# Kernel optimization log

Hardware: AMD Instinct MI355X
Metric: run time of the kernel (lower is better)

Reference implementation:

```python
"""Hybrid autoregressive decoder trunk of DEPTH layers (Hymba-style parallel head groups).

Each layer, with adaLN shift/scale/gate taken from a per-sequence conditioning vector c:
  x += 1/2 * g1 * SwiGLU(mod1(RMSNorm(x)))                       # macaron half-step FFN
  x += g2 * W_out [ DiffAttn heads | S5 SSM groups ](mod2(RMSNorm(x)))  # parallel head groups
  x += 1/2 * g3 * SwiGLU(mod3(RMSNorm(x)))                       # macaron half-step FFN
The attention and SSM head groups read one combined input projection, and their outputs are
concatenated into one output projection. Differential attention uses QK-norm and a T5
relative-position bias table shared by all layers. Everything is causal.
Inputs: x (BATCH, SEQ, D_MODEL) float32, c (BATCH, D_MODEL) float32, plus parameters.
Output: (BATCH, SEQ, D_MODEL).
"""
import math
import jax, jax.numpy as jnp
from jax import lax

D_MODEL = 2048
BATCH = 1
SEQ = 8192
DEPTH = 2

MIX_WIDTH = D_MODEL
ATT_WIDTH = MIX_WIDTH // 2
SSM_WIDTH = MIX_WIDTH - ATT_WIDTH
DIFF_HEAD_DIM = 64
V_HEAD_DIM = 2 * DIFF_HEAD_DIM
N_ATT_HEADS = ATT_WIDTH // V_HEAD_DIM
SSM_GROUP = 16
N_SSM_GROUPS = SSM_WIDTH // SSM_GROUP
SSM_STATE = 64
IN_WIDTH = 3 * ATT_WIDTH + SSM_WIDTH
D_FF = 256 * ((8 * D_MODEL // 3 + 255) // 256)
N_BUCKETS = 32
MAX_DISTANCE = 128
Q_BLOCK = 128
N_COND = 9
NORM_EPS = 1e-6
SUBLN_EPS = 1e-5
NEG_INF = -1e30


def rms_norm(x, g, eps=NORM_EPS):
    xf = x.astype(jnp.float32)
    y = xf * lax.rsqrt(jnp.mean(xf * xf, axis=-1, keepdims=True) + eps)
    return (y * g.astype(jnp.float32)).astype(x.dtype)


def modulate(h, shift, scale):
    return h * (1.0 + scale[:, None, :]) + shift[:, None, :]


def swiglu(h, w_gate, w_up, w_down):
    return (jax.nn.silu(h @ w_gate) * (h @ w_up)) @ w_down


def t5_causal_buckets(dist):
    max_exact = N_BUCKETS // 2
    d = jnp.maximum(dist, 1).astype(jnp.float32)
    large = max_exact + (jnp.log(d / max_exact) / math.log(MAX_DISTANCE / max_exact)
                         * (N_BUCKETS - max_exact)).astype(jnp.int32)
    large = jnp.minimum(large, N_BUCKETS - 1)
    return jnp.where(dist < max_exact, dist, large)


def diff_attention(q, k, v, bias_dist, lam):
    b, L = q.shape[0], q.shape[1]
    nb = L // Q_BLOCK
    scale = DIFF_HEAD_DIM ** -0.5
    k_pos = jnp.arange(L)
    q_blocks = q.reshape(b, nb, Q_BLOCK, N_ATT_HEADS, 2, DIFF_HEAD_DIM).transpose(1, 0, 2, 3, 4, 5)

    def one_block(args):
        q_blk, idx = args
        q_pos = idx * Q_BLOCK + jnp.arange(Q_BLOCK)
        dist = q_pos[:, None] - k_pos[None, :]
        s = jnp.einsum('bqhme,bkhme->bhmqk', q_blk, k).astype(jnp.float32) * scale
        bias = bias_dist[jnp.clip(dist, 0, L - 1)].transpose(2, 0, 1)
        s = jnp.where(dist >= 0, s + bias[None, :, None], NEG_INF)
        p = jax.nn.softmax(s, axis=-1)
        a = p[:, :, 0] - lam * p[:, :, 1]
        return jnp.einsum('bhqk,bkhd->bqhd', a.astype(v.dtype), v)

    o = lax.map(one_block, (q_blocks, jnp.arange(nb)))
    return o.transpose(1, 0, 2, 3, 4).reshape(b, L, N_ATT_HEADS, V_HEAD_DIM)


def ssm_combine(e1, e2):
    a1, b1 = e1
    a2, b2 = e2
    return a1 * a2, a2 * b1 + b2


def s5_ssm(u, lam_re, lam_im, log_step, b_re, b_im, c_re, c_im, d):
    f32 = jnp.float32
    uf = u.astype(f32)
    lam = lax.complex(jnp.minimum(lam_re.astype(f32), -1e-4), lam_im.astype(f32))
    step = jnp.exp(log_step.astype(f32))[:, None]
    lam_bar = jnp.exp(lam * step)
    b_bar = ((lam_bar - 1.0) / lam)[:, :, None] * lax.complex(b_re.astype(f32), b_im.astype(f32))
    bu = jnp.einsum('blgh,gph->blgp', uf.astype(jnp.complex64), b_bar)
    a = jnp.broadcast_to(lam_bar, bu.shape)
    _, states = lax.associative_scan(ssm_combine, (a, bu), axis=1)
    cm = lax.complex(c_re.astype(f32), c_im.astype(f32))
    y = jnp.einsum('blgp,ghp->blgh', states, cm).real + d.astype(f32) * uf
    return y.astype(u.dtype)


def hybrid_mixer(h, bias_dist, layer_idx, w_in, w_out, q_norm_g, k_norm_g,
                 lq1, lk1, lq2, lk2, subln_g,
                 lam_re, lam_im, log_step, b_re, b_im, c_re, c_im, d, glu_w, glu_b):
    b, L = h.shape[0], h.shape[1]
    proj = h @ w_in
    q, k, v, u = jnp.split(proj, [ATT_WIDTH, 2 * ATT_WIDTH, 3 * ATT_WIDTH], axis=-1)
    q = rms_norm(q.reshape(b, L, N_ATT_HEADS, 2, DIFF_HEAD_DIM), q_norm_g)
    k = rms_norm(k.reshape(b, L, N_ATT_HEADS, 2, DIFF_HEAD_DIM), k_norm_g)
    v = v.reshape(b, L, N_ATT_HEADS, V_HEAD_DIM)
    lam_init = 0.8 - 0.6 * math.exp(-0.3 * layer_idx)
    f32 = jnp.float32
    lam = (jnp.exp(jnp.sum(lq1.astype(f32) * lk1.astype(f32)))
           - jnp.exp(jnp.sum(lq2.astype(f32) * lk2.astype(f32))) + lam_init)
    att = diff_attention(q, k, v, bias_dist, lam)
    att = (rms_norm(att, subln_g, SUBLN_EPS) * (1.0 - lam_init)).reshape(b, L, ATT_WIDTH)
    y = s5_ssm(u.reshape(b, L, N_SSM_GROUPS, SSM_GROUP), lam_re, lam_im, log_step,
               b_re, b_im, c_re, c_im, d)
    y = jax.nn.gelu(y.reshape(b, L, SSM_WIDTH))
    y = y * jax.nn.sigmoid(y @ glu_w + glu_b)
    return jnp.concatenate([att, y], axis=-1) @ w_out


def setup_inputs(seed: int = 0) -> dict:
    key = jax.random.key(seed)
    ks = jax.random.split(key, 32)
    f32 = jnp.float32

    def nrm(k, shape, scale):
        return jax.random.normal(k, shape, f32) * scale

    P, G, Hc = SSM_STATE, N_SSM_GROUPS, SSM_GROUP
    lam_im0 = math.pi * jnp.arange(P, dtype=f32)
    return {
        'x': nrm(ks[0], (BATCH, SEQ, D_MODEL), 1.0),
        'c': nrm(ks[1], (BATCH, D_MODEL), 1.0),
        'rel_bias': nrm(ks[2], (N_BUCKETS, N_ATT_HEADS), 0.5),
        'ada_w': nrm(ks[3], (DEPTH, D_MODEL, N_COND * D_MODEL), D_MODEL ** -0.5),
        'ada_b': nrm(ks[4], (DEPTH, N_COND * D_MODEL), 0.02),
        'norm_g': 1.0 + nrm(ks[5], (DEPTH, 3, D_MODEL), 0.02),
        'ffn1_w_gate': nrm(ks[6], (DEPTH, D_MODEL, D_FF), D_MODEL ** -0.5),
        'ffn1_w_up': nrm(ks[7], (DEPTH, D_MODEL, D_FF), D_MODEL ** -0.5),
        'ffn1_w_down': nrm(ks[8], (DEPTH, D_FF, D_MODEL), D_FF ** -0.5),
        'ffn2_w_gate': nrm(ks[9], (DEPTH, D_MODEL, D_FF), D_MODEL ** -0.5),
        'ffn2_w_up': nrm(ks[10], (DEPTH, D_MODEL, D_FF), D_MODEL ** -0.5),
        'ffn2_w_down': nrm(ks[11], (DEPTH, D_FF, D_MODEL), D_FF ** -0.5),
        'w_in': nrm(ks[12], (DEPTH, D_MODEL, IN_WIDTH), D_MODEL ** -0.5),
        'w_out': nrm(ks[13], (DEPTH, MIX_WIDTH, D_MODEL), MIX_WIDTH ** -0.5),
        'q_norm_g': 1.0 + nrm(ks[14], (DEPTH, DIFF_HEAD_DIM), 0.02),
        'k_norm_g': 1.0 + nrm(ks[15], (DEPTH, DIFF_HEAD_DIM), 0.02),
        'lambda_q1': nrm(ks[16], (DEPTH, DIFF_HEAD_DIM), 0.1),
        'lambda_k1': nrm(ks[17], (DEPTH, DIFF_HEAD_DIM), 0.1),
        'lambda_q2': nrm(ks[18], (DEPTH, DIFF_HEAD_DIM), 0.1),
        'lambda_k2': nrm(ks[19], (DEPTH, DIFF_HEAD_DIM), 0.1),
        'subln_g': 1.0 + nrm(ks[20], (DEPTH, V_HEAD_DIM), 0.02),
        'ssm_lambda_re': -0.5 + nrm(ks[21], (DEPTH, G, P), 0.01),
        'ssm_lambda_im': lam_im0 + nrm(ks[22], (DEPTH, G, P), 0.01),
        'ssm_log_step': jax.random.uniform(ks[23], (DEPTH, G), f32,
                                           math.log(1e-3), math.log(1e-1)),
        'ssm_b_re': nrm(ks[24], (DEPTH, G, P, Hc), (2.0 * Hc) ** -0.5),
        'ssm_b_im': nrm(ks[25], (DEPTH, G, P, Hc), (2.0 * Hc) ** -0.5),
        'ssm_c_re': nrm(ks[26], (DEPTH, G, Hc, P), (2.0 * P) ** -0.5),
        'ssm_c_im': nrm(ks[27], (DEPTH, G, Hc, P), (2.0 * P) ** -0.5),
        'ssm_d': nrm(ks[28], (DEPTH, G, Hc), 1.0),
        'ssm_glu_w': nrm(ks[29], (DEPTH, SSM_WIDTH, SSM_WIDTH), SSM_WIDTH ** -0.5),
        'ssm_glu_b': nrm(ks[30], (DEPTH, SSM_WIDTH), 0.02),
    }


def reference(x, c, rel_bias, ada_w, ada_b, norm_g,
              ffn1_w_gate, ffn1_w_up, ffn1_w_down, ffn2_w_gate, ffn2_w_up, ffn2_w_down,
              w_in, w_out, q_norm_g, k_norm_g, lambda_q1, lambda_k1, lambda_q2, lambda_k2,
              subln_g, ssm_lambda_re, ssm_lambda_im, ssm_log_step,
              ssm_b_re, ssm_b_im, ssm_c_re, ssm_c_im, ssm_d, ssm_glu_w, ssm_glu_b):
    L = x.shape[1]
    bias_dist = rel_bias.astype(jnp.float32)[t5_causal_buckets(jnp.arange(L, dtype=jnp.int32))]
    cond = jax.nn.silu(c)
    for i in range(DEPTH):
        mod = cond @ ada_w[i] + ada_b[i]
        sh1, sc1, g1, sh2, sc2, g2, sh3, sc3, g3 = jnp.split(mod, N_COND, axis=-1)
        h = modulate(rms_norm(x, norm_g[i, 0]), sh1, sc1)
        x = x + 0.5 * g1[:, None, :] * swiglu(h, ffn1_w_gate[i], ffn1_w_up[i], ffn1_w_down[i])
        h = modulate(rms_norm(x, norm_g[i, 1]), sh2, sc2)
        m = hybrid_mixer(h, bias_dist, i, w_in[i], w_out[i], q_norm_g[i], k_norm_g[i],
                         lambda_q1[i], lambda_k1[i], lambda_q2[i], lambda_k2[i], subln_g[i],
                         ssm_lambda_re[i], ssm_lambda_im[i], ssm_log_step[i],
                         ssm_b_re[i], ssm_b_im[i], ssm_c_re[i], ssm_c_im[i], ssm_d[i],
                         ssm_glu_w[i], ssm_glu_b[i])
        x = x + g2[:, None, :] * m
        h = modulate(rms_norm(x, norm_g[i, 2]), sh3, sc3)
        x = x + 0.5 * g3[:, None, :] * swiglu(h, ffn2_w_gate[i], ffn2_w_up[i], ffn2_w_down[i])
    return x
```

## Files before the change

### kernel.hip

```cpp
#include <hip/hip_runtime.h>
#include <hip/hip_cooperative_groups.h>
#include <cstdio>
#include <cstdint>
namespace cg = cooperative_groups;
#ifndef MK_ONE_LAUNCH
#define MK_ONE_LAUNCH 1
#endif
namespace pg8 {
#define PG8_LAS __attribute__((address_space(3)))
typedef unsigned short bf16_t;
typedef short bf16x8 __attribute__((ext_vector_type(8)));
typedef float f32x4 __attribute__((ext_vector_type(4)));
typedef unsigned u32x4 __attribute__((ext_vector_type(4)));
constexpr int BM = 256, BK = 64, HALF = 128, HTB = HALF * BK * 2  , STAGE_BYTES = 8 * HTB, NXCD = 8, WGM = 8;

__host__ __device__ __forceinline__ int lds_byte(int r, int c) { const int st = (r >> 4) * 2 + (c >> 5), rr = r & 15, cc = c & 31, ob = rr * 64 + cc * 2; return st * 1024 + (ob ^ (((ob >> 9) & 1) << 5)); }
__host__ __device__ __forceinline__ void stage_rc(int b, int& R, int& C) { const int st = b / 1024, sb = b % 1024, swz = sb ^ (((sb >> 9) & 1) << 5); R = (st >> 1) * 16 + swz / 64; C = (st & 1) * 32 + (swz % 64) / 2; }
__host__ __device__ __forceinline__ int perm32(int rho) { const int n = rho >> 4, i = rho & 15; return 8 * (i >> 2) + 4 * n + (i & 3); }

struct Unit { int pm, pn; };
struct Gemm { const bf16_t* A; const bf16_t* Bt; int M, N, K; };

struct StaticOrder {
    int nM, nN, nwg, G, c;
    __host__ __device__ void init(int M, int N, int G_, int c_) { nM = M / BM; nN = N / BM; nwg = nM * nN; G = G_; c = c_; }
    __host__ __device__ bool next(int i, Unit& u) const {
        const long L = (long)i * G + c; if (L >= nwg) return false;
        int wgid = (int)L; { const int q = nwg / NXCD, r = nwg % NXCD, xcd = wgid % NXCD, off = wgid / NXCD; wgid = (xcd < r ? xcd * (q + 1) : r * (q + 1) + (xcd - r) * q) + off; }
        const int nig = WGM * nN, gid = wgid / nig, fm = gid * WGM, gsz = (nM - fm) < WGM ? (nM - fm) : WGM;
        u.pm = fm + ((wgid % nig) % gsz); u.pn = (wgid % nig) / gsz; return true;
    }
    __device__ __forceinline__ void a_ready(const Unit&) const {}
    __device__ __forceinline__ void done(const Unit&) const {}
};

__device__ __forceinline__ unsigned cvt_pk_bf16(float lo, float hi) { unsigned r; asm volatile("v_cvt_pk_bf16_f32 %0, %1, %2" : "=v"(r) : "v"(lo), "v"(hi)); return r; }
typedef float f32x2 __attribute__((ext_vector_type(2)));
__device__ __forceinline__ float sigmoid_f(float v) { return __builtin_amdgcn_rcpf(1.0f + __builtin_amdgcn_exp2f(-1.4426950408889634f * v)); }
struct EpiSwiGlu {
    static constexpr bool PERM = true, AFTER_DRAIN = false;
    bf16_t* O; int ldc;
    __device__ __forceinline__ void operator()(const f32x4 (&acc)[2][2][4][2], const Unit& u, int wr, int wc, int fr, int fq) const {
        const int row0 = u.pm * BM + wr * 64 + fr, col0 = u.pn * HALF + wc * 32 + 8 * fq;
#pragma unroll
        for (int ai = 0; ai < 2; ++ai)
#pragma unroll
            for (int m = 0; m < 4; ++m) { bf16_t* rowp = O + (size_t)(row0 + ai * HALF + m * 16) * ldc + col0;
                const f32x4 g0 = acc[ai][0][m][0], g1 = acc[ai][0][m][1], u0 = acc[ai][1][m][0], u1 = acc[ai][1][m][1];
                float v[8];
#pragma unroll
                for (int i = 0; i < 4; ++i) { v[i] = g0[i] * sigmoid_f(g0[i]) * u0[i]; v[4 + i] = g1[i] * sigmoid_f(g1[i]) * u1[i]; }
                u32x4 w; w.x = cvt_pk_bf16(v[0], v[1]); w.y = cvt_pk_bf16(v[2], v[3]); w.z = cvt_pk_bf16(v[4], v[5]); w.w = cvt_pk_bf16(v[6], v[7]);
                *(u32x4*)rowp = w; }
    }
};
struct EpiResGate {
    static constexpr bool PERM = false, AFTER_DRAIN = false;
    const float* xin; float* xout; const float* gate; float coef; int ldc;
    __device__ __forceinline__ void operator()(const f32x4 (&acc)[2][2][4][2], const Unit& u, int wr, int wc, int fr, int fq) const {
        const int row0 = u.pm * BM + wr * 64 + fr, col0 = u.pn * BM + wc * 32 + 4 * fq;
        f32x4 gv[2][2];
#pragma unroll
        for (int bj = 0; bj < 2; ++bj)
#pragma unroll
            for (int n = 0; n < 2; ++n) gv[bj][n] = *(const f32x4*)(gate + col0 + bj * HALF + n * 16) * coef;
#pragma unroll
        for (int ai = 0; ai < 2; ++ai)
#pragma unroll
            for (int m = 0; m < 4; ++m) { const size_t off = (size_t)(row0 + ai * HALF + m * 16) * ldc + col0;
#pragma unroll
                for (int bj = 0; bj < 2; ++bj)
#pragma unroll
                    for (int n = 0; n < 2; ++n) { const f32x4 xi = *(const f32x4*)(xin + off + bj * HALF + n * 16);
                        *(f32x4*)(xout + off + bj * HALF + n * 16) = xi + gv[bj][n] * acc[ai][bj][m][n]; }
                if (m & 1) asm volatile("" ::: "memory"); }
    }
};
struct EpiWin {
    static constexpr bool PERM = true, AFTER_DRAIN = false;
    bf16_t *Q, *K, *V, *U; const float *qg, *kg; float qscale;
    __device__ __forceinline__ void operator()(const f32x4 (&acc)[2][2][4][2], const Unit& u, int wr, int wc, int fr, int fq) const {
        const int sec = u.pn >> 2, tile = u.pn & 3; const int row0 = u.pm * BM + wr * 64 + fr;
        if (sec < 2) {
            const float* gn = sec == 0 ? qg : kg; const float sc = sec == 0 ? qscale : 1.0f;
            bf16_t* base = sec == 0 ? Q : K;
            f32x4 gv[2][2];
#pragma unroll
            for (int bj = 0; bj < 2; ++bj)
#pragma unroll
// ... 445 lines not shown
__device__ __forceinline__ float wave_sum(float v) {
#pragma unroll
    for (int o = 1; o < 64; o <<= 1) v += __shfl_xor(v, o);
    return v;
}

#define RLX_AGENT __ATOMIC_RELAXED, __HIP_MEMORY_SCOPE_AGENT
constexpr int CW_BAR = 65536;
constexpr int MISC_OFF = LDS_BYTES - 64;
#define XB_TMO      128
#define XB_XCNT(j)  (256  + 64 * (j))
#define XB_XSUB(j)  (1280 + 64 * (j))
#define XB_XGEN(j)  (2304 + 64 * (j))
#define XB_TOP      3328
#define XB_TOPGEN   3392
#define XCD_BAR_WORDS 3456
#define XB_SPIN_CAP (1u << 18)

__device__ __forceinline__ unsigned xb_ld(unsigned* p)              { return __hip_atomic_load(p, __ATOMIC_RELAXED, __HIP_MEMORY_SCOPE_AGENT); }
__device__ __forceinline__ unsigned xb_add(unsigned* p, unsigned v) { return __hip_atomic_fetch_add(p, v, __ATOMIC_RELAXED, __HIP_MEMORY_SCOPE_AGENT); }
__device__ __forceinline__ unsigned xb_xcc_id() { return (unsigned)__builtin_amdgcn_s_getreg((3 << 11) | 20) & 0xFu; }
#define XB_SPIN(cond, bar) do { unsigned _sp = 0; while (cond) { __builtin_amdgcn_s_sleep(1); \
    if ((++_sp & 255u) == 0u) { if (xb_ld(&(bar)[XB_TMO])) break; if (_sp > XB_SPIN_CAP) { atomicAdd(&(bar)[XB_TMO], 1u); break; } } } } while (0)

struct XcdBarrier {
    unsigned* bar; unsigned x;
    volatile LAS unsigned* st;
};

__device__ __forceinline__ XcdBarrier xcd_barrier_post(unsigned* bar, volatile LAS unsigned* st) {
    XcdBarrier b; b.bar = bar; b.x = xb_xcc_id(); b.st = st;
    if (threadIdx.x == 0) (void)xb_add(&bar[XB_XCNT(b.x)], 1u);
    return b;
}
__device__ __forceinline__ void xcd_barrier_complete(unsigned* bar, unsigned x, unsigned& nloc, unsigned& nx) {
    const unsigned G = gridDim.x * gridDim.y * gridDim.z;
    unsigned sum, cnt, mine, sp = 0u;
    for (;;) {
        sum = 0u; cnt = 0u; mine = 0u;
#pragma unroll
        for (unsigned j = 0; j < 16; ++j) { const unsigned c = xb_ld(&bar[XB_XCNT(j)]); sum += c; cnt += (c > 0u) ? 1u : 0u; mine = (j == x) ? c : mine; }
        if (sum == G) break;
        __builtin_amdgcn_s_sleep(1);
        if ((++sp & 255u) == 0u) { if (xb_ld(&bar[XB_TMO])) break; if (sp > XB_SPIN_CAP) { atomicAdd(&bar[XB_TMO], 1u); break; } }
    }
    nloc = mine > 0u ? mine : 1u; nx = cnt > 0u ? cnt : 1u;
}

__device__ __forceinline__ void xcd_barrier(const XcdBarrier& b) {
    asm volatile("s_waitcnt vmcnt(0)" ::: "memory");
    __syncthreads();
    if (threadIdx.x == 0) {
        unsigned* bar = b.bar;
        __builtin_amdgcn_s_waitcnt(0);
        unsigned nloc = b.st[0], nx = b.st[1];
        if (nloc == 0u) { xcd_barrier_complete(bar, b.x, nloc, nx); b.st[0] = nloc; b.st[1] = nx; }
        const unsigned old = xb_add(&bar[XB_XSUB(b.x)], 1u);
        const unsigned gen = old / nloc;
        if (old + 1u == (gen + 1u) * nloc) {
            __builtin_amdgcn_fence(__ATOMIC_RELEASE, "agent");
            asm volatile("s_waitcnt vmcnt(0)" ::: "memory");
            const unsigned og = xb_add(&bar[XB_TOP], 1u);
            const unsigned tg = og / nx;
            if (og + 1u == (tg + 1u) * nx) xb_add(&bar[XB_TOPGEN], 1u);
            else XB_SPIN(xb_ld(&bar[XB_TOPGEN]) == tg, bar);
            __builtin_amdgcn_fence(__ATOMIC_ACQUIRE, "agent");
            xb_add(&bar[XB_XGEN(b.x)], 1u);
            asm volatile("s_waitcnt vmcnt(0)" ::: "memory");
        } else {
            XB_SPIN(xb_ld(&bar[XB_XGEN(b.x)]) == gen, bar);
            __builtin_amdgcn_fence(__ATOMIC_ACQUIRE, "agent");
            asm volatile("s_waitcnt vmcnt(0)" ::: "memory");
        }
    }
    __syncthreads();
}

struct Frame {
    LAS unsigned char* lds;
    int tid, lane, wave, vcu, G;
};
__device__ __forceinline__ Frame frame_opaque(const Frame& F0) { Frame F = F0; asm volatile("" : "+v"(F.tid)); F.lane = F.tid & 63; return F; }

__device__ __forceinline__ void p0_transpose_item(const float* W, int K, int N, bf16* WT, int k0, int n0, int drow0, LAS float* scr, int lane) {
#pragma unroll 8
    for (int i = 0; i < 32; ++i) { const int kk = 2 * i + (lane >> 5); scr[kk * 33 + (lane & 31)] = W[(size_t)(k0 + kk) * N + n0 + (lane & 31)]; }
    LDS_WAIT(); asm volatile("" ::: "memory");
    const int c = lane & 7;
#pragma unroll
    for (int j = 0; j < 4; ++j) { const int n = (lane >> 3) + 8 * j; const LAS float* s = scr + (8 * c) * 33 + n;
        v4u o; o.x = pk2(s[0 * 33], s[1 * 33]); o.y = pk2(s[2 * 33], s[3 * 33]); o.z = pk2(s[4 * 33], s[5 * 33]); o.w = pk2(s[6 * 33], s[7 * 33]);
        *(v4u*)(WT + (size_t)(drow0 + n) * K + k0 + 8 * c) = o; }
    LDS_WAIT(); asm volatile("" ::: "memory");
}
__device__ __forceinline__ void p0_matrix_item(const float* W, int K, int N, bf16* WT, int mode, int item, LAS float* scr, int lane) {
    const int nblk = N / 32, kb = item / nblk, nb = item % nblk, k0 = 64 * kb, n0 = 32 * nb;
    int drow0 = n0;
    if (mode == 1 || mode == 2) drow0 = (n0 >> 7) * 256 + (mode - 1) * 128 + (n0 & 127);
    else if (mode == 3 && n0 < 2048) { const int pn = n0 >> 8, cc = n0 & 255; drow0 = pn * 256 + ((cc >> 5) & 1) * 128 + (cc >> 6) * 32; }
    p0_transpose_item(W, K, N, WT, k0, n0, drow0, scr, lane);
}
struct In { const float* p[31]; };
__device__ __forceinline__ const float* inp(int i) { const float* const __attribute__((address_space(4)))* t = (const float* const __attribute__((address_space(4)))*)__builtin_amdgcn_kernarg_segment_ptr(); asm volatile("" : "+s"(t)); return t[i]; }
__device__ __forceinline__ int t5_bucket(int d) {
    if (d < 16) return d;
    int b = 16; b += d >= 19; b += d >= 21; b += d >= 24; b += d >= 27; b += d >= 31; b += d >= 35; b += d >= 40; b += d >= 46; b += d >= 52; b += d >= 59; b += d >= 67; b += d >= 77; b += d >= 87; b += d >= 99; b += d >= 113;
    return b;
}
__device__ __forceinline__ void p0_prologue(const Frame& F0, unsigned char* ws) { const Frame F = frame_opaque(F0);
    LAS float* scr = (LAS float*)(F.lds + F.wave * 16384);
    const int gw = F.vcu * NWAVES + F.wave, NGW = F.G * NWAVES;
    if (blockIdx.x == 0) { float* bd = (float*)(ws + WS_BIASD); const float* rb = inp(2);
        for (int i = F.tid; i < 1024; i += NWAVES * 64) { const int h = i >> 7, d = i & 127; bd[i] = (rb[t5_bucket(d) * 8 + h] - rb[31 * 8 + h]) * LOG2E; } }
    { float* mod = (float*)(ws + WS_CTL); const float* cvec = inp(1);
      for (int it = gw; it < 144 * 16; it += NGW) { const int cb = it % 144, kc = it / 144, layer = cb / 72, col = (cb % 72) * 256 + F.lane * 4;
          const float* W = inp(3) + ((size_t)layer * DM + kc * 128) * (NCOND * DM) + col;
          f32x4 acc = (f32x4){0.f, 0.f, 0.f, 0.f}; if (kc == 0) acc = *(const f32x4*)(inp(4) + layer * (NCOND * DM) + col);
#pragma unroll 8
          for (int kk = 0; kk < 128; ++kk) { const float cv = cvec[kc * 128 + kk]; const float sv = cv * pg8::sigmoid_f(cv); acc += sv * *(const f32x4*)(W + (size_t)kk * (NCOND * DM)); }
          float* dst = mod + layer * (NCOND * DM) + col; atomicAdd(dst, acc[0]); atomicAdd(dst + 1, acc[1]); atomicAdd(dst + 2, acc[2]); atomicAdd(dst + 3, acc[3]); } }
    constexpr int I_F = (DM / 64) * (DFF / 32), I_IN = (DM / 64) * (INW / 32), I_OUT = (DM / 64) * (DM / 32), I_GLU = (SW / 64) * (SW / 32);
    constexpr int PER_LAYER = 6 * I_F + I_IN + I_OUT + I_GLU;
    for (int it = gw; it < DEPTH * PER_LAYER; it += NGW) {
        const int li = it / PER_LAYER; int r = it % PER_LAYER;
        const size_t fo = (size_t)li * DM * DFF;
        bf16* wgu1 = (bf16*)(ws + WS_WGU) + (size_t)(li * 2 + 0) * 2 * DFF * DM; bf16* wgu2 = (bf16*)(ws + WS_WGU) + (size_t)(li * 2 + 1) * 2 * DFF * DM;
        bf16* wd1 = (bf16*)(ws + WS_WD) + (size_t)(li * 2 + 0) * DM * DFF; bf16* wd2 = (bf16*)(ws + WS_WD) + (size_t)(li * 2 + 1) * DM * DFF;
        if (r < I_F) { p0_matrix_item(inp(6) + fo, DM, DFF, wgu1, 1, r, scr, F.lane); continue; } r -= I_F;
        if (r < I_F) { p0_matrix_item(inp(7) + fo, DM, DFF, wgu1, 2, r, scr, F.lane); continue; } r -= I_F;
        if (r < I_F) { p0_matrix_item(inp(8) + fo, DFF, DM, wd1, 0, r, scr, F.lane); continue; } r -= I_F;
        if (r < I_F) { p0_matrix_item(inp(9) + fo, DM, DFF, wgu2, 1, r, scr, F.lane); continue; } r -= I_F;
        if (r < I_F) { p0_matrix_item(inp(10) + fo, DM, DFF, wgu2, 2, r, scr, F.lane); continue; } r -= I_F;
        if (r < I_F) { p0_matrix_item(inp(11) + fo, DFF, DM, wd2, 0, r, scr, F.lane); continue; } r -= I_F;
        if (r < I_IN) { p0_matrix_item(inp(12) + (size_t)li * DM * INW, DM, INW, (bf16*)(ws + WS_WIN) + (size_t)li * INW * DM, 3, r, scr, F.lane); continue; } r -= I_IN;
        if (r < I_OUT) { p0_matrix_item(inp(13) + (size_t)li * DM * DM, DM, DM, (bf16*)(ws + WS_WOUT) + (size_t)li * DM * DM, 0, r, scr, F.lane); continue; } r -= I_OUT;
        p0_matrix_item(inp(29) + (size_t)li * SW * SW, SW, SW, (bf16*)(ws + WS_WGLU) + (size_t)li * SW * SW, 0, r, scr, F.lane);
    }
}

__device__ __forceinline__ void norm_phase(const Frame& F0, const float* xin, const float* gnorm, const float* shift, const float* scale, bf16* H) { const Frame F = frame_opaque(F0);
    const int gw = F.vcu * NWAVES + F.wave, NGW = F.G * NWAVES;
    f32x4 gam[8], sh[8];
#pragma unroll
    for (int j = 0; j < 8; ++j) { const int idx = 4 * F.lane + 256 * j; gam[j] = *(const f32x4*)(gnorm + idx) * (1.0f + *(const f32x4*)(scale + idx)); sh[j] = *(const f32x4*)(shift + idx); }
    for (int m = gw; m < SEQ; m += NGW) {
        const f32x4* xr = (const f32x4*)(xin + (size_t)m * DM) + F.lane;
        f32x4 v[8]; float s = 0.f;
#pragma unroll
        for (int j = 0; j < 8; ++j) { v[j] = xr[64 * j]; s += (v[j].x * v[j].x + v[j].y * v[j].y) + (v[j].z * v[j].z + v[j].w * v[j].w); }
        const float rstd = __builtin_amdgcn_rsqf(wave_sum(s) * (1.0f / DM) + 1e-6f);
        v2u* o8 = (v2u*)(H + (size_t)m * DM) + F.lane;
#pragma unroll
        for (int j = 0; j < 8; ++j) { const f32x4 y = v[j] * rstd * gam[j] + sh[j]; v2u w; w.x = pk2(y.x, y.y); w.y = pk2(y.z, y.w); o8[64 * j] = w; }
    }
}

__device__ __forceinline__ void combine_phase(const Frame& F0, const bf16* OP, bf16* CAT, const float* lq1, const float* lk1, const float* lq2, const float* lk2, const float* subg, float lam_init) { const Frame F = frame_opaque(F0);
    const int gw = F.vcu * NWAVES + F.wave, NGW = F.G * NWAVES;
    const float lam = expf(wave_sum(lq1[F.lane] * lk1[F.lane])) - expf(wave_sum(lq2[F.lane] * lk2[F.lane])) + lam_init;
    const int h = F.lane >> 3, j0 = (F.lane & 7) * 16;
    float gs[16];
#pragma unroll
    for (int i = 0; i < 16; ++i) gs[i] = subg[j0 + i] * (1.0f - lam_init);
    for (int m = gw; m < SEQ; m += NGW) {
        const bf16* p1 = OP + (size_t)m * 2048 + (2 * h) * 128 + j0; const bf16* p2 = p1 + 128;
        const v4u a0 = *(const v4u*)p1, a1 = *(const v4u*)(p1 + 8), b0 = *(const v4u*)p2, b1 = *(const v4u*)(p2 + 8);
        float o[16];
#pragma unroll
        for (int i = 0; i < 4; ++i) { o[2 * i] = pg8::bf_lo(a0[i]) - lam * pg8::bf_lo(b0[i]); o[2 * i + 1] = pg8::bf_hi(a0[i]) - lam * pg8::bf_hi(b0[i]);
                                      o[8 + 2 * i] = pg8::bf_lo(a1[i]) - lam * pg8::bf_lo(b1[i]); o[8 + 2 * i + 1] = pg8::bf_hi(a1[i]) - lam * pg8::bf_hi(b1[i]); }
        float ss = 0.f;
#pragma unroll
        for (int i = 0; i < 16; ++i) ss += o[i] * o[i];
        ss += __shfl_xor(ss, 1); ss += __shfl_xor(ss, 2); ss += __shfl_xor(ss, 4);
        const float r = __builtin_amdgcn_rsqf(ss * (1.0f / 128.0f) + 1e-5f);
        v4u w0, w1;
#pragma unroll
        for (int i = 0; i < 4; ++i) { w0[i] = pk2(o[2 * i] * r * gs[2 * i], o[2 * i + 1] * r * gs[2 * i + 1]); w1[i] = pk2(o[8 + 2 * i] * r * gs[8 + 2 * i], o[8 + 2 * i + 1] * r * gs[8 + 2 * i + 1]); }
        bf16* q = CAT + (size_t)m * 2048 + h * 128 + j0; *(v4u*)q = w0; *(v4u*)(q + 8) = w1;
    }
}

struct SsmP { const float *lam_re, *lam_im, *log_step, *b_re, *b_im, *c_re, *c_im, *dv; };
__device__ __forceinline__ void cexp_s(float lr, float li, float s, float& er, float& ei) {
    const float m = expf(lr * s);
    double tr = (double)li * (double)s * 0.15915494309189535; tr -= floor(tr);
    const float a = (float)(tr * 6.283185307179586);
    float sn, cs; sincosf(a, &sn, &cs); er = m * cs; ei = m * sn;
}
__device__ __forceinline__ void ssm_lam(const SsmP& P, int g, int p, float& lr, float& li, float& step) {
    lr = fminf(P.lam_re[g * NP + p], -1e-4f); li = P.lam_im[g * NP + p]; step = expf(P.log_step[g]);
}
__device__ __forceinline__ void ssm_bfrag(const SsmP& P, int g, int lane, bf16x8 (&bfr)[8]) {
    const int q = lane >> 4, ci = lane & 15, hb = 8 * (q & 1);
#pragma unroll
    for (int pb = 0; pb < 4; ++pb) { const int p = 16 * pb + ci; float lr, li, step, ar, ai; ssm_lam(P, g, p, lr, li, step); cexp_s(lr, li, step, ar, ai);
        const float nr = ar - 1.0f, ni = ai, den = 1.0f / (lr * lr + li * li); const float cr = (nr * lr + ni * li) * den, cim = (ni * lr - nr * li) * den;
        const float* br = P.b_re + ((size_t)g * NP + p) * HC + hb; const float* bi = P.b_im + ((size_t)g * NP + p) * HC + hb;
        const f32x4 r0 = *(const f32x4*)br, r1 = *(const f32x4*)(br + 4), i0 = *(const f32x4*)bi, i1 = *(const f32x4*)(bi + 4);
        const f32x4 re0 = cr * r0 - cim * i0, re1 = cr * r1 - cim * i1, im0 = cr * i0 + cim * r0, im1 = cr * i1 + cim * r1;
        v4u wr_, wi_; wr_.x = pk2(re0[0], re0[1]); wr_.y = pk2(re0[2], re0[3]); wr_.z = pk2(re1[0], re1[1]); wr_.w = pk2(re1[2], re1[3]);
        wi_.x = pk2(im0[0], im0[1]); wi_.y = pk2(im0[2], im0[3]); wi_.z = pk2(im1[0], im1[1]); wi_.w = pk2(im1[2], im1[3]);
        if (q >= 2) { wr_ = (v4u){0u, 0u, 0u, 0u}; wi_ = (v4u){0u, 0u, 0u, 0u}; }
        bfr[pb] = __builtin_bit_cast(bf16x8, wr_); bfr[4 + pb] = __builtin_bit_cast(bf16x8, wi_); }
}
constexpr int BU_STRIDE = 132, XB_STRIDE = 136;
__device__ __forceinline__ void ssm_bu_to_lds(bf16x8 af, const bf16x8 (&bfr)[8], LAS float* bu, int lane) {
    const int q = lane >> 4, ci = lane & 15;
#pragma unroll
    for (int nb = 0; nb < 8; ++nb) { const f32x4 d = __builtin_amdgcn_mfma_f32_16x16x32_bf16(af, bfr[nb], (f32x4){0.f, 0.f, 0.f, 0.f}, 0, 0, 0);
#pragma unroll
        for (int r = 0; r < 4; ++r) bu[(4 * q + r) * BU_STRIDE + 16 * nb + ci] = d[r]; }
}
__device__ __forceinline__ bf16x8 ssm_load_u(const bf16* U, int g, int t, int q) {
    bf16x8 af = (bf16x8){0, 0, 0, 0, 0, 0, 0, 0};
    if (q < 2) af = *(const bf16x8*)(U + (size_t)t * SW + g * HC + 8 * q);
    return af;
}
__device__ __forceinline__ void ssm_pass1(const Frame& F0, const SsmP& P, const bf16* U, float* XEND) { const Frame F = frame_opaque(F0);
    const int gw = F.vcu * NWAVES + F.wave, NGW = F.G * NWAVES, lane = F.lane, q = lane >> 4, ci = lane & 15;
// ... 9 lines not shown
            LDS_WAIT();
#pragma unroll
            for (int tt = 0; tt < 16; ++tt) { const float br_ = bu[tt * BU_STRIDE + lane], bi_ = bu[tt * BU_STRIDE + 64 + lane];
                const float nxr = ar * xr - ai * xi + br_, nxi = ar * xi + ai * xr + bi_; xr = nxr; xi = nxi; }
            LDS_WAIT();
        }
        *(f32x2v*)(XEND + ((size_t)it * NP + lane) * 2) = (f32x2v){xr, xi};
    }
}
__device__ __forceinline__ float gelu_tanh(float x) {
    const float z = x + 0.044715f * x * x * x;
    return x * __builtin_amdgcn_rcpf(1.0f + __builtin_amdgcn_exp2f(-2.0f * 0.7978845608028654f * LOG2E * z));
}
__device__ __forceinline__ void ssm_pass2(const Frame& F0, const SsmP& P, const bf16* U, const float* XEND, bf16* YG) { const Frame F = frame_opaque(F0);
    const int gw = F.vcu * NWAVES + F.wave, NGW = F.G * NWAVES, lane = F.lane, q = lane >> 4, ci = lane & 15;
    LAS float* bu = (LAS float*)(F.lds + F.wave * 16384);
    LAS bf16* xb = (LAS bf16*)(F.lds + F.wave * 16384 + 16 * BU_STRIDE * 4);
    for (int it = gw; it < NG * NCHUNK; it += NGW) { const int g = it / NCHUNK, c = it % NCHUNK, t0 = c * SCHUNK;
        bf16x8 bfr[8]; ssm_bfrag(P, g, lane, bfr);
        float lr, li, step, ar, ai; ssm_lam(P, g, lane, lr, li, step); cexp_s(lr, li, step, ar, ai);
        float xr = 0.f, xi = 0.f;
        { float aTr, aTi; cexp_s(lr, li, step * (float)SCHUNK, aTr, aTi);
          for (int cc = 0; cc < c; ++cc) { const f32x2v e = *(const f32x2v*)(XEND + ((size_t)(g * NCHUNK + cc) * NP + lane) * 2);
              const float nxr = aTr * xr - aTi * xi + e.x, nxi = aTr * xi + aTi * xr + e.y; xr = nxr; xi = nxi; } }
        bf16x8 cf[4];
#pragma unroll
        for (int kb = 0; kb < 4; ++kb) { const float* src = (kb < 2 ? P.c_re : P.c_im) + ((size_t)g * HC + ci) * NP + 32 * (kb & 1) + 8 * q; const float sg = kb < 2 ? 1.0f : -1.0f;
            const f32x4 a = *(const f32x4*)src * sg, b = *(const f32x4*)(src + 4) * sg;
            v4u w; w.x = pk2(a[0], a[1]); w.y = pk2(a[2], a[3]); w.z = pk2(b[0], b[1]); w.w = pk2(b[2], b[3]); cf[kb] = __builtin_bit_cast(bf16x8, w); }
        const f32x4 dv4 = *(const f32x4*)(P.dv + g * HC + 4 * q);
        bf16x8 af = ssm_load_u(U, g, t0 + ci, q);
        for (int sb = 0; sb < SCHUNK / 16; ++sb) {
            ssm_bu_to_lds(af, bfr, bu, lane);
            if (sb + 1 < SCHUNK / 16) af = ssm_load_u(U, g, t0 + (sb + 1) * 16 + ci, q);
            const int t = t0 + sb * 16 + ci;
            const v2u uu = *(const v2u*)(U + (size_t)t * SW + g * HC + 4 * q);
            LDS_WAIT();
#pragma unroll
            for (int tt = 0; tt < 16; ++tt) { const float br_ = bu[tt * BU_STRIDE + lane], bi_ = bu[tt * BU_STRIDE + 64 + lane];
                const float nxr = ar * xr - ai * xi + br_, nxi = ar * xi + ai * xr + bi_; xr = nxr; xi = nxi;
                const unsigned pk = pk2(xr, xi); xb[tt * XB_STRIDE + lane] = (bf16)(pk & 0xffffu); xb[tt * XB_STRIDE + 64 + lane] = (bf16)(pk >> 16); }
            LDS_WAIT();
            f32x4 yd = (f32x4){0.f, 0.f, 0.f, 0.f};
#pragma unroll
            for (int kb = 0; kb < 4; ++kb) { const bf16x8 xf = *(const LAS bf16x8*)(xb + ci * XB_STRIDE + 32 * kb + 8 * q); yd = __builtin_amdgcn_mfma_f32_16x16x32_bf16(cf[kb], xf, yd, 0, 0, 0); }
            const float y0 = gelu_tanh(yd[0] + dv4[0] * pg8::bf_lo(uu.x)), y1 = gelu_tanh(yd[1] + dv4[1] * pg8::bf_hi(uu.x));
            const float y2 = gelu_tanh(yd[2] + dv4[2] * pg8::bf_lo(uu.y)), y3 = gelu_tanh(yd[3] + dv4[3] * pg8::bf_hi(uu.y));
            v2u w; w.x = pk2(y0, y1); w.y = pk2(y2, y3);
            *(v2u*)(YG + (size_t)t * SW + g * HC + 4 * q) = w;
            LDS_WAIT();
        }
    }
}

struct Args { In in; float* out; unsigned char* ws; int ph_lo, ph_hi; };
constexpr int N_PHASES = 1 + 12 * DEPTH;
__global__ void __launch_bounds__(NWAVES * 64, 2) mega_fwd(Args args) {
    extern __shared__ __attribute__((aligned(16))) unsigned char lds[];
    cg::grid_group grid = cg::this_grid();
    Frame F;
    F.lds = (LAS unsigned char*)lds;
    F.tid = threadIdx.x; F.lane = F.tid & 63; F.wave = __builtin_amdgcn_readfirstlane(F.tid >> 6);
    F.G = gridDim.x; { const int bx = blockIdx.x; F.vcu = (F.G % 8 == 0) ? (bx % 8) * (F.G / 8) + bx / 8 : bx; }
    const int lo = args.ph_lo, hi = args.ph_hi;
    if (F.tid < 16) ((LAS unsigned*)(F.lds + MISC_OFF))[F.tid] = 0u;
    __syncthreads();
    XcdBarrier bar = xcd_barrier_post((unsigned*)(args.ws + WS_CTL) + CW_BAR, (volatile LAS unsigned*)(F.lds + MISC_OFF));
    int ph = 0;
#define PH_ON (ph >= lo && ph < hi)
#define PH_END do { if (ph >= lo && ph + 1 < hi) { if (ph == 0) grid.sync(); else xcd_barrier(bar); } ++ph; } while (0)
#define PH_LOCALS unsigned char* ws = args.ws; float* xout = args.out; int li = li_, f = f_; asm volatile("" : "+s"(ws), "+s"(xout), "+s"(li), "+s"(f)); \
    const float* md = (const float*)(ws + WS_CTL) + li * (NCOND * DM); const float* ng = inp(5) + (size_t)li * 3 * DM; const int sub = f == 0 ? 0 : 2; \
    const float* xcur = (li == 0 && f == 0) ? inp(0) : (const float*)xout; (void)md; (void)ng; (void)sub; (void)xcur;

    if (PH_ON) p0_prologue(F, args.ws);
    PH_END;

    for (int li_ = 0; li_ < DEPTH; ++li_) {
        for (int f_ = 0; f_ < 2; ++f_) {
            if (PH_ON) { PH_LOCALS; norm_phase(F, xcur, ng + sub * DM, md + (3 * sub) * DM, md + (3 * sub + 1) * DM, (bf16*)(ws + WS_H)); }
            PH_END;
            if (PH_ON) { PH_LOCALS; pg8::Gemm g{(const bf16*)(ws + WS_H), (const bf16*)(ws + WS_WGU) + (size_t)(li * 2 + f) * 2 * DFF * DM, SEQ, 2 * DFF, DM}; pg8::StaticOrder S; S.init(SEQ, 2 * DFF, F.G, (int)blockIdx.x);
                pg8::EpiSwiGlu E{(bf16*)(ws + WS_ACT), DFF};
                pg8::gemm_phase<pg8::EpiSwiGlu, pg8::StaticOrder, true, true>(F.lds, g, S, E); }
            PH_END;
            if (PH_ON) { PH_LOCALS; pg8::Gemm g{(const bf16*)(ws + WS_ACT), (const bf16*)(ws + WS_WD) + (size_t)(li * 2 + f) * DM * DFF, SEQ, DM, DFF}; pg8::StaticOrder S; S.init(SEQ, DM, F.G, (int)blockIdx.x);
                pg8::EpiResGate E{xcur, xout, md + (3 * sub + 2) * DM, 0.5f, DM};
                pg8::gemm_phase<pg8::EpiResGate, pg8::StaticOrder, true, true>(F.lds, g, S, E); }
            PH_END;
            if (f_ == 1) break;
            if (PH_ON) { PH_LOCALS; norm_phase(F, xout, ng + 1 * DM, md + 3 * DM, md + 4 * DM, (bf16*)(ws + WS_H)); }
            PH_END;
            if (PH_ON) { PH_LOCALS; pg8::Gemm g{(const bf16*)(ws + WS_H), (const bf16*)(ws + WS_WIN) + (size_t)li * INW * DM, SEQ, INW, DM}; pg8::StaticOrder S; S.init(SEQ, INW, F.G, (int)blockIdx.x);
                pg8::EpiWin E{(bf16*)(ws + WS_Q), (bf16*)(ws + WS_K), (bf16*)(ws + WS_V), (bf16*)(ws + WS_U), inp(14) + li * 64, inp(15) + li * 64, attn_body::C2};
                pg8::gemm_phase<pg8::EpiWin, pg8::StaticOrder, true, true>(F.lds, g, S, E); }
            PH_END;
#define SSM_PARAMS SsmP P{inp(21) + (size_t)li * NG * NP, inp(22) + (size_t)li * NG * NP, inp(23) + li * NG, inp(24) + (size_t)li * NG * NP * HC, inp(25) + (size_t)li * NG * NP * HC, \
                   inp(26) + (size_t)li * NG * HC * NP, inp(27) + (size_t)li * NG * HC * NP, inp(28) + li * NG * HC}
            if (PH_ON) { PH_LOCALS;
#ifndef NO_ATTN
                { const attn_body::AttnTensors AT{(const attn_body::bf16*)(ws + WS_Q), (const attn_body::bf16*)(ws + WS_K), (const attn_body::bf16*)(ws + WS_V), (attn_body::bf16*)(ws + WS_OP), (const float*)(ws + WS_BIASD)};
                  attn_body::attn_phase<8>((char*)lds, AT, F.vcu); }
#endif
#ifndef NO_SSM
                { SSM_PARAMS; ssm_pass1(F, P, (const bf16*)(ws + WS_U), (float*)(ws + WS_XEND)); }
#endif
                }
            PH_END;
            if (PH_ON) { PH_LOCALS; combine_phase(F, (const bf16*)(ws + WS_OP), (bf16*)(ws + WS_CAT), inp(16) + li * 64, inp(17) + li * 64, inp(18) + li * 64, inp(19) + li * 64, inp(20) + li * 128, li == 0 ? 0.2f : 0.35550906759096924f);
#ifndef NO_SSM
                { SSM_PARAMS; ssm_pass2(F, P, (const bf16*)(ws + WS_U), (const float*)(ws + WS_XEND), (bf16*)(ws + WS_YG)); }
#endif
                }
            PH_END;
            if (PH_ON) { PH_LOCALS; pg8::Gemm g{(const bf16*)(ws + WS_YG), (const bf16*)(ws + WS_WGLU) + (size_t)li * SW * SW, SEQ, SW, SW}; pg8::StaticOrder S; S.init(SEQ, SW, F.G, (int)blockIdx.x);
                pg8::EpiGlu E{(const bf16*)(ws + WS_YG), (bf16*)(ws + WS_CAT), inp(30) + li * SW};
                pg8::gemm_phase<pg8::EpiGlu, pg8::StaticOrder, true, true>(F.lds, g, S, E); }
            PH_END;
            if (PH_ON) { PH_LOCALS; pg8::Gemm g{(const bf16*)(ws + WS_CAT), (const bf16*)(ws + WS_WOUT) + (size_t)li * DM * DM, SEQ, DM, DM}; pg8::StaticOrder S; S.init(SEQ, DM, F.G, (int)blockIdx.x);
                pg8::EpiResGate E{xout, xout, md + 5 * DM, 1.0f, DM};
                pg8::gemm_phase<pg8::EpiResGate, pg8::StaticOrder, true, true>(F.lds, g, S, E); }
            PH_END;
        }
    }
#undef PH_ON
#undef PH_END
#undef PH_LOCALS
#undef SSM_PARAMS
}

extern "C" void kernel_launch(void* const* d_in, const int* in_sizes, int n_in, void* d_out, int out_size, void* d_ws, size_t ws_size, hipStream_t stream) {
    static int grid = 0;
    if (grid == 0) {
        if (n_in != 31 || in_sizes[0] != SEQ * DM || out_size != SEQ * DM || ws_size < WS_END) { fprintf(stderr, "kernel_launch: unexpected shapes (n_in %d, in0 %d, out %d, ws %zu < %zu?); nothing launched\n", n_in, n_in > 0 ? in_sizes[0] : -1, out_size, ws_size, (size_t)WS_END); grid = -1; return; }
        int dev = 0, cus = 0, per_cu = 0;
        if (hipGetDevice(&dev) != hipSuccess || hipDeviceGetAttribute(&cus, hipDeviceAttributeMultiprocessorCount, dev) != hipSuccess) { fprintf(stderr, "kernel_launch: device query failed\n"); grid = -1; return; }
        if (hipFuncSetAttribute((const void*)mega_fwd, hipFuncAttributeMaxDynamicSharedMemorySize, LDS_BYTES) != hipSuccess) { fprintf(stderr, "kernel_launch: hipFuncSetAttribute failed\n"); grid = -1; return; }
        if (hipOccupancyMaxActiveBlocksPerMultiprocessor(&per_cu, (const void*)mega_fwd, NWAVES * 64, LDS_BYTES) != hipSuccess || per_cu < 1) { fprintf(stderr, "kernel_launch: occupancy query says %d\n", per_cu); per_cu = 1; }
        (void)hipGetLastError();
        grid = cus;
        if (grid != 256) { fprintf(stderr, "kernel_launch: built for a 256-CU device, got %d\n", grid); grid = -1; return; }
    }
    if (grid < 0) return;
    if (hipMemsetAsync((char*)d_ws + WS_CTL, 0, CTL_ZERO_BYTES, stream) != hipSuccess) { fprintf(stderr, "kernel_launch: memset failed\n"); return; }
    Args a{};
    for (int i = 0; i < 31; ++i) a.in.p[i] = (const float*)d_in[i];
    a.out = (float*)d_out; a.ws = (unsigned char*)d_ws;
#if MK_ONE_LAUNCH
    a.ph_lo = 0; a.ph_hi = N_PHASES;
    void* kargs[] = {&a};
    hipError_t e = hipLaunchCooperativeKernel((const void*)mega_fwd, dim3(grid), dim3(NWAVES * 64), kargs, LDS_BYTES, stream);
    if (e != hipSuccess) fprintf(stderr, "kernel_launch: cooperative launch failed: %s\n", hipGetErrorString(e));
#else
    for (int ph = 0; ph < N_PHASES; ++ph) { a.ph_lo = ph; a.ph_hi = ph + 1;
        hipLaunchKernelGGL(mega_fwd, dim3(grid), dim3(NWAVES * 64), LDS_BYTES, stream, a);
        const hipError_t le = hipPeekAtLastError();
        if (le != hipSuccess) { fprintf(stderr, "kernel_launch: launch %d failed: %s\n", ph, hipGetErrorName(le)); break; } }
#endif
}
```

Before: 3.632 ms.

## Defer weight conversion into idle tail blocks of gate/up and GLU GEMM phases

The upfront fp32-to-bf16 weight transpose prologue now converts only the matrices needed first: the gate/up weights of both FFNs in layer 0 and the gate/up weights of the second FFN in layer 1. The remaining matrices are converted by blocks with index 128 and above, after they finish their share of the gate/up and GLU GEMM phases, so this work fills tail idle time before the next barrier. The transpose tile grows from 64x32 to 64x64, loads are vectorised, and the next tile's load is software-pipelined against the current tile's store. The adaLN conditioning matvec is split into finer K chunks. In exchange, the phases that carry the deferred work can run longer if blocks 128 and up are not actually idle there, and correctness depends on each converted weight being ready before the phase that reads it.

After: 3.600 ms. Within noise of the previous version (-0.9%).

```diff
diff --git a/kernel.hip b/kernel.hip
--- a/kernel.hip
+++ b/kernel.hip
@@ -5,6 +5,9 @@
 namespace cg = cooperative_groups;
 #ifndef MK_ONE_LAUNCH
 #define MK_ONE_LAUNCH 1
+#endif
+#ifndef MK_TAILFILL
+#define MK_TAILFILL 1
 #endif
 namespace pg8 {
 #define PG8_LAS __attribute__((address_space(3)))
@@ -616,23 +619,28 @@
 };
 __device__ __forceinline__ Frame frame_opaque(const Frame& F0) { Frame F = F0; asm volatile("" : "+v"(F.tid)); F.lane = F.tid & 63; return F; }
 
-__device__ __forceinline__ void p0_transpose_item(const float* W, int K, int N, bf16* WT, int k0, int n0, int drow0, LAS float* scr, int lane) {
-#pragma unroll 8
-    for (int i = 0; i < 32; ++i) { const int kk = 2 * i + (lane >> 5); scr[kk * 33 + (lane & 31)] = W[(size_t)(k0 + kk) * N + n0 + (lane & 31)]; }
+struct TrItem { const float* W; bf16* WT; int K, N, mode, k0, n0; };
+__device__ __forceinline__ int tr_drow(int mode, int n) {
+    if (mode == 1 || mode == 2) return (n >> 7) * 256 + (mode - 1) * 128 + (n & 127);
+    if (mode == 3 && n < 2048) { const int pn = n >> 8, cc = n & 255; return pn * 256 + ((cc >> 5) & 1) * 128 + (cc >> 6) * 32 + (cc & 31); }
+    return n;
+}
+__device__ __forceinline__ void tr_load(const TrItem& t, int lane, f32x4 (&v)[16]) {
+    const float* src = t.W + (size_t)(t.k0 + (lane >> 4)) * t.N + t.n0 + 4 * (lane & 15);
+#pragma unroll
+    for (int i = 0; i < 16; ++i) v[i] = *(const f32x4*)(src + (size_t)(4 * i) * t.N);
+}
+__device__ __forceinline__ void tr_store(const TrItem& t, int lane, const f32x4 (&v)[16], LAS float* scr) {
+    const int r = lane >> 4, c4 = lane & 15;
+#pragma unroll
+    for (int i = 0; i < 16; ++i) { LAS float* d = scr + (4 * i + r) * 65 + 4 * c4; d[0] = v[i][0]; d[1] = v[i][1]; d[2] = v[i][2]; d[3] = v[i][3]; }
     LDS_WAIT(); asm volatile("" ::: "memory");
     const int c = lane & 7;
 #pragma unroll
-    for (int j = 0; j < 4; ++j) { const int n = (lane >> 3) + 8 * j; const LAS float* s = scr + (8 * c) * 33 + n;
-        v4u o; o.x = pk2(s[0 * 33], s[1 * 33]); o.y = pk2(s[2 * 33], s[3 * 33]); o.z = pk2(s[4 * 33], s[5 * 33]); o.w = pk2(s[6 * 33], s[7 * 33]);
-        *(v4u*)(WT + (size_t)(drow0 + n) * K + k0 + 8 * c) = o; }
+    for (int j = 0; j < 8; ++j) { const int n = (lane >> 3) + 8 * j; const LAS float* s = scr + (8 * c) * 65 + n;
+        v4u o; o.x = pk2(s[0 * 65], s[1 * 65]); o.y = pk2(s[2 * 65], s[3 * 65]); o.z = pk2(s[4 * 65], s[5 * 65]); o.w = pk2(s[6 * 65], s[7 * 65]);
+        *(v4u*)(t.WT + (size_t)tr_drow(t.mode, t.n0 + n) * t.K + t.k0 + 8 * c) = o; }
     LDS_WAIT(); asm volatile("" ::: "memory");
-}
-__device__ __forceinline__ void p0_matrix_item(const float* W, int K, int N, bf16* WT, int mode, int item, LAS float* scr, int lane) {
-    const int nblk = N / 32, kb = item / nblk, nb = item % nblk, k0 = 64 * kb, n0 = 32 * nb;
-    int drow0 = n0;
-    if (mode == 1 || mode == 2) drow0 = (n0 >> 7) * 256 + (mode - 1) * 128 + (n0 & 127);
-    else if (mode == 3 && n0 < 2048) { const int pn = n0 >> 8, cc = n0 & 255; drow0 = pn * 256 + ((cc >> 5) & 1) * 128 + (cc >> 6) * 32; }
-    p0_transpose_item(W, K, N, WT, k0, n0, drow0, scr, lane);
 }
 struct In { const float* p[31]; };
 __device__ __forceinline__ const float* inp(int i) { const float* const __attribute__((address_space(4)))* t = (const float* const __attribute__((address_space(4)))*)__builtin_amdgcn_kernarg_segment_ptr(); asm volatile("" : "+s"(t)); return t[i]; }
@@ -641,35 +649,65 @@
     int b = 16; b += d >= 19; b += d >= 21; b += d >= 24; b += d >= 27; b += d >= 31; b += d >= 35; b += d >= 40; b += d >= 46; b += d >= 52; b += d >= 59; b += d >= 67; b += d >= 77; b += d >= 87; b += d >= 99; b += d >= 113;
     return b;
 }
-__device__ __forceinline__ void p0_prologue(const Frame& F0, unsigned char* ws) { const Frame F = frame_opaque(F0);
-    LAS float* scr = (LAS float*)(F.lds + F.wave * 16384);
-    const int gw = F.vcu * NWAVES + F.wave, NGW = F.G * NWAVES;
+constexpr int I_F = (DM / 64) * (DFF / 64), I_IN = (DM / 64) * (INW / 64), I_OUT = (DM / 64) * (DM / 64), I_GLU = (SW / 64) * (SW / 64);
+constexpr int PER_LAYER = 6 * I_F + I_IN + I_OUT + I_GLU;
+__device__ __forceinline__ TrItem tr_decode(unsigned char* ws, int it) {
+    const int li = it / PER_LAYER; int r = it % PER_LAYER; TrItem t;
+    const size_t fo = (size_t)li * DM * DFF;
+    if (r < 6 * I_F) { const int w = r / I_F; r -= w * I_F; const int ffn = w / 3, kind = w % 3;
+        t.W = inp(6 + w) + fo;
+        if (kind < 2) { t.K = DM; t.N = DFF; t.mode = 1 + kind; t.WT = (bf16*)(ws + WS_WGU) + (size_t)(li * 2 + ffn) * 2 * DFF * DM; }
+        else { t.K = DFF; t.N = DM; t.mode = 0; t.WT = (bf16*)(ws + WS_WD) + (size_t)(li * 2 + ffn) * DM * DFF; } }
+    else if ((r -= 6 * I_F) < I_IN) { t.W = inp(12) + (size_t)li * DM * INW; t.K = DM; t.N = INW; t.mode = 3; t.WT = (bf16*)(ws + WS_WIN) + (size_t)li * INW * DM; }
+    else if ((r -= I_IN) < I_OUT) { t.W = inp(13) + (size_t)li * DM * DM; t.K = DM; t.N = DM; t.mode = 0; t.WT = (bf16*)(ws + WS_WOUT) + (size_t)li * DM * DM; }
+    else { r -= I_OUT; t.W = inp(29) + (size_t)li * SW * SW; t.K = SW; t.N = SW; t.mode = 0; t.WT = (bf16*)(ws + WS_WGLU) + (size_t)li * SW * SW; }
+    const int nblk = t.N / 64; t.k0 = 64 * (r / nblk); t.n0 = 64 * (r % nblk); return t;
+}
+__device__ __forceinline__ void convert_job(const Frame& F0, unsigned char* ws, int a0, int a1, int b0, int b1, int c0, int c1, int gm, int rank, int nw) { const Frame F = frame_opaque(F0);
+    LAS float* scr = (LAS float*)(F.lds + F.wave * 16640);
+    const int na = a1 - a0, nab = na + (b1 - b0), ntot = nab + (c1 - c0);
+#define CJ_IDX(j) ((j) < na ? a0 + (j) : (j) < nab ? b0 + ((j) - na) : c0 + ((j) - nab))
+    { int j = rank; TrItem cur; f32x4 va[16], vb[16];
+      if (j < ntot) { cur = tr_decode(ws, CJ_IDX(j)); tr_load(cur, F.lane, va); }
+      while (j < ntot) { const int nx = j + nw; const bool hn = nx < ntot; TrItem nxt = cur;
+          if (hn) { nxt = tr_decode(ws, CJ_IDX(nx)); tr_load(nxt, F.lane, vb); }
+          tr_store(cur, F.lane, va, scr);
+          if (!hn) break;
+          cur = nxt; j = nx;
+#pragma unroll
+          for (int i = 0; i < 16; ++i) va[i] = vb[i]; } }
+#undef CJ_IDX
+    if (gm) { float* mod = (float*)(ws + WS_CTL); const float* cvec = inp(1); const int nl = gm == 3 ? 2 : 1, l0 = gm == 2 ? 1 : 0;
+      for (int it = rank; it < nl * 72 * 32; it += nw) { const int cb = it % (nl * 72), kc = it / (nl * 72), layer = l0 + cb / 72, col = (cb % 72) * 256 + F.lane * 4;
+          const float* W = inp(3) + ((size_t)layer * DM + kc * 64) * (NCOND * DM) + col;
+          f32x4 acc = (f32x4){0.f, 0.f, 0.f, 0.f}; if (kc == 0) acc = *(const f32x4*)(inp(4) + layer * (NCOND * DM) + col);
+#pragma unroll 16
+          for (int kk = 0; kk < 64; ++kk) { const float cv = cvec[kc * 64 + kk]; const float sv = cv * pg8::sigmoid_f(cv); acc += sv * *(const f32x4*)(W + (size_t)kk * (NCOND * DM)); }
+          float* dst = mod + layer * (NCOND * DM) + col; atomicAdd(dst, acc[0]); atomicAdd(dst + 1, acc[1]); atomicAdd(dst + 2, acc[2]); atomicAdd(dst + 3, acc[3]); } }
+}
+__device__ __forceinline__ void p0_prologue(const Frame& F, unsigned char* ws) {
     if (blockIdx.x == 0) { float* bd = (float*)(ws + WS_BIASD); const float* rb = inp(2);
         for (int i = F.tid; i < 1024; i += NWAVES * 64) { const int h = i >> 7, d = i & 127; bd[i] = (rb[t5_bucket(d) * 8 + h] - rb[31 * 8 + h]) * LOG2E; } }
-    { float* mod = (float*)(ws + WS_CTL); const float* cvec = inp(1);
-      for (int it = gw; it < 144 * 16; it += NGW) { const int cb = it % 144, kc = it / 144, layer = cb / 72, col = (cb % 72) * 256 + F.lane * 4;
-          const float* W = inp(3) + ((size_t)layer * DM + kc * 128) * (NCOND * DM) + col;
-          f32x4 acc = (f32x4){0.f, 0.f, 0.f, 0.f}; if (kc == 0) acc = *(const f32x4*)(inp(4) + layer * (NCOND * DM) + col);
-#pragma unroll 8
-          for (int kk = 0; kk < 128; ++kk) { const float cv = cvec[kc * 128 + kk]; const float sv = cv * pg8::sigmoid_f(cv); acc += sv * *(const f32x4*)(W + (size_t)kk * (NCOND * DM)); }
-          float* dst = mod + layer * (NCOND * DM) + col; atomicAdd(dst, acc[0]); atomicAdd(dst + 1, acc[1]); atomicAdd(dst + 2, acc[2]); atomicAdd(dst + 3, acc[3]); } }
-    constexpr int I_F = (DM / 64) * (DFF / 32), I_IN = (DM / 64) * (INW / 32), I_OUT = (DM / 64) * (DM / 32), I_GLU = (SW / 64) * (SW / 32);
-    constexpr int PER_LAYER = 6 * I_F + I_IN + I_OUT + I_GLU;
-    for (int it = gw; it < DEPTH * PER_LAYER; it += NGW) {
-        const int li = it / PER_LAYER; int r = it % PER_LAYER;
-        const size_t fo = (size_t)li * DM * DFF;
-        bf16* wgu1 = (bf16*)(ws + WS_WGU) + (size_t)(li * 2 + 0) * 2 * DFF * DM; bf16* wgu2 = (bf16*)(ws + WS_WGU) + (size_t)(li * 2 + 1) * 2 * DFF * DM;
-        bf16* wd1 = (bf16*)(ws + WS_WD) + (size_t)(li * 2 + 0) * DM * DFF; bf16* wd2 = (bf16*)(ws + WS_WD) + (size_t)(li * 2 + 1) * DM * DFF;
-        if (r < I_F) { p0_matrix_item(inp(6) + fo, DM, DFF, wgu1, 1, r, scr, F.lane); continue; } r -= I_F;
-        if (r < I_F) { p0_matrix_item(inp(7) + fo, DM, DFF, wgu1, 2, r, scr, F.lane); continue; } r -= I_F;
-        if (r < I_F) { p0_matrix_item(inp(8) + fo, DFF, DM, wd1, 0, r, scr, F.lane); continue; } r -= I_F;
-        if (r < I_F) { p0_matrix_item(inp(9) + fo, DM, DFF, wgu2, 1, r, scr, F.lane); continue; } r -= I_F;
-        if (r < I_F) { p0_matrix_item(inp(10) + fo, DM, DFF, wgu2, 2, r, scr, F.lane); continue; } r -= I_F;
-        if (r < I_F) { p0_matrix_item(inp(11) + fo, DFF, DM, wd2, 0, r, scr, F.lane); continue; } r -= I_F;
-        if (r < I_IN) { p0_matrix_item(inp(12) + (size_t)li * DM * INW, DM, INW, (bf16*)(ws + WS_WIN) + (size_t)li * INW * DM, 3, r, scr, F.lane); continue; } r -= I_IN;
-        if (r < I_OUT) { p0_matrix_item(inp(13) + (size_t)li * DM * DM, DM, DM, (bf16*)(ws + WS_WOUT) + (size_t)li * DM * DM, 0, r, scr, F.lane); continue; } r -= I_OUT;
-        p0_matrix_item(inp(29) + (size_t)li * SW * SW, SW, SW, (bf16*)(ws + WS_WGLU) + (size_t)li * SW * SW, 0, r, scr, F.lane);
-    }
+#if MK_TAILFILL
+    convert_job(F, ws, 0, 2 * I_F, 3 * I_F, 5 * I_F, PER_LAYER + 3 * I_F, PER_LAYER + 5 * I_F, 3, F.vcu * NWAVES + F.wave, F.G * NWAVES);
+#else
+    convert_job(F, ws, 0, DEPTH * PER_LAYER, 0, 0, 0, 0, 3, F.vcu * NWAVES + F.wave, F.G * NWAVES);
+#endif
+}
+__device__ __forceinline__ void tail_job_gateup(const Frame& F, unsigned char* ws, int li, int f) {
+#if MK_TAILFILL
+    if (blockIdx.x < 128) return;
+    const int rank = ((int)blockIdx.x - 128) * NWAVES + F.wave, nw = 128 * NWAVES, base = li * PER_LAYER;
+    if (f == 0) convert_job(F, ws, base + 2 * I_F, base + 3 * I_F, base + 6 * I_F, base + PER_LAYER, 0, 0, 0, rank, nw);
+    else { const int nb = (li + 1 < DEPTH) ? base + PER_LAYER : 0; convert_job(F, ws, base + 5 * I_F, base + 6 * I_F, nb, nb + (li + 1 < DEPTH ? I_F : 0), 0, 0, 0, rank, nw); }
+#endif
+}
+__device__ __forceinline__ void tail_job_glu(const Frame& F, unsigned char* ws, int li) {
+#if MK_TAILFILL
+    if (blockIdx.x < 128 || li + 1 >= DEPTH) return;
+    const int rank = ((int)blockIdx.x - 128) * NWAVES + F.wave, nw = 128 * NWAVES, base = (li + 1) * PER_LAYER;
+    convert_job(F, ws, base + I_F, base + 2 * I_F, 0, 0, 0, 0, 0, rank, nw);
+#endif
 }
 
 __device__ __forceinline__ void norm_phase(const Frame& F0, const float* xin, const float* gnorm, const float* shift, const float* scale, bf16* H) { const Frame F = frame_opaque(F0);
@@ -845,7 +883,8 @@
             PH_END;
             if (PH_ON) { PH_LOCALS; pg8::Gemm g{(const bf16*)(ws + WS_H), (const bf16*)(ws + WS_WGU) + (size_t)(li * 2 + f) * 2 * DFF * DM, SEQ, 2 * DFF, DM}; pg8::StaticOrder S; S.init(SEQ, 2 * DFF, F.G, (int)blockIdx.x);
                 pg8::EpiSwiGlu E{(bf16*)(ws + WS_ACT), DFF};
-                pg8::gemm_phase<pg8::EpiSwiGlu, pg8::StaticOrder, true, true>(F.lds, g, S, E); }
+                pg8::gemm_phase<pg8::EpiSwiGlu, pg8::StaticOrder, true, true>(F.lds, g, S, E);
+                tail_job_gateup(F, ws, li, f); }
             PH_END;
             if (PH_ON) { PH_LOCALS; pg8::Gemm g{(const bf16*)(ws + WS_ACT), (const bf16*)(ws + WS_WD) + (size_t)(li * 2 + f) * DM * DFF, SEQ, DM, DFF}; pg8::StaticOrder S; S.init(SEQ, DM, F.G, (int)blockIdx.x);
                 pg8::EpiResGate E{xcur, xout, md + (3 * sub + 2) * DM, 0.5f, DM};
@@ -878,7 +917,8 @@
             PH_END;
             if (PH_ON) { PH_LOCALS; pg8::Gemm g{(const bf16*)(ws + WS_YG), (const bf16*)(ws + WS_WGLU) + (size_t)li * SW * SW, SEQ, SW, SW}; pg8::StaticOrder S; S.init(SEQ, SW, F.G, (int)blockIdx.x);
                 pg8::EpiGlu E{(const bf16*)(ws + WS_YG), (bf16*)(ws + WS_CAT), inp(30) + li * SW};
-                pg8::gemm_phase<pg8::EpiGlu, pg8::StaticOrder, true, true>(F.lds, g, S, E); }
+                pg8::gemm_phase<pg8::EpiGlu, pg8::StaticOrder, true, true>(F.lds, g, S, E);
+                tail_job_glu(F, ws, li); }
             PH_END;
             if (PH_ON) { PH_LOCALS; pg8::Gemm g{(const bf16*)(ws + WS_CAT), (const bf16*)(ws + WS_WOUT) + (size_t)li * DM * DM, SEQ, DM, DM}; pg8::StaticOrder S; S.init(SEQ, DM, F.G, (int)blockIdx.x);
                 pg8::EpiResGate E{xout, xout, md + 5 * DM, 1.0f, DM};
```
